# Kernel optimization log

Hardware: AMD Instinct MI355X
Metric: run time of the kernel (lower is better)

Reference implementation:

```python
"""Hybrid bidirectional encoder layer (Hymba-style parallel head groups).

One pre-RMSNorm mixer sub-layer with a residual connection:
  h = RMSNorm(x)
  [c_q | c_kv | k_rope | z_a | u | v | z_b] = h @ w_in   (one combined input projection)
  group A: multi-head latent attention (low-rank q and kv, decoupled rotary key, QK-norm),
           bidirectional dense softmax swept over 128-query blocks
  group B: chunked gMLP spatial gating, out = u * (W_s v + b) inside 128-position chunks
  each group: RMSNorm(out) * silu(gate)   (Mamba-style widened branch gate)
  y = x + concat(A, B) @ w_out

Inputs:  x (BATCH, SEQ, D_MODEL) float32, positions (BATCH, SEQ) int32, weights.
Output:  (BATCH, SEQ, D_MODEL).
"""
import math
import jax, jax.numpy as jnp
from jax import lax
import numpy as np

D_MODEL = 1024
BATCH = 4
SEQ = 4096
DEPTH = 1

A_HEADS = 8
A_V_DIM = 64
A_WIDTH = A_HEADS * A_V_DIM
QK_NOPE_DIM = 64
QK_ROPE_DIM = 32
QK_DIM = QK_NOPE_DIM + QK_ROPE_DIM
Q_LORA_RANK = 256
KV_LORA_RANK = 128
ROPE_THETA = 10000.0
Q_BLOCK = 128
B_HEADS = 8
B_HEAD_DIM = 64
B_WIDTH = B_HEADS * B_HEAD_DIM
CHUNK = 128
D_MIX = A_WIDTH + B_WIDTH

IN_SPLITS = (Q_LORA_RANK, KV_LORA_RANK, QK_ROPE_DIM, A_WIDTH, B_WIDTH, B_WIDTH, B_WIDTH)
D_IN = Q_LORA_RANK + KV_LORA_RANK + QK_ROPE_DIM + A_WIDTH + 3 * B_WIDTH
EPS = 1e-6


def rms_norm(x, g):
    xf = x.astype(jnp.float32)
    y = xf * lax.rsqrt(jnp.mean(xf * xf, axis=-1, keepdims=True) + EPS)
    return (y * g.astype(jnp.float32)).astype(x.dtype)


def rope_cos_sin(positions):
    inv_freq = 1.0 / (ROPE_THETA ** (jnp.arange(0, QK_ROPE_DIM, 2, dtype=jnp.float32) / QK_ROPE_DIM))
    ang = positions.astype(jnp.float32)[..., None] * inv_freq
    return jnp.cos(ang)[:, :, None, :], jnp.sin(ang)[:, :, None, :]


def apply_rope(t, cos, sin):
    tf = t.astype(jnp.float32)
    t1, t2 = jnp.split(tf, 2, axis=-1)
    out = jnp.concatenate([t1 * cos - t2 * sin, t2 * cos + t1 * sin], axis=-1)
    return out.astype(t.dtype)


def split_cols(t, sizes):
    offs = np.cumsum(sizes)[:-1].tolist()
    return jnp.split(t, offs, axis=-1)


def setup_inputs(seed: int = 0) -> dict:
    key = jax.random.key(seed)
    ks = jax.random.split(key, 18)
    f32 = jnp.float32
    x = jax.random.normal(ks[0], (BATCH, SEQ, D_MODEL), f32)
    offset = jax.random.randint(ks[1], (BATCH, 1), 0, 1024, dtype=jnp.int32)
    positions = (jnp.arange(SEQ, dtype=jnp.int32)[None, :] + offset).astype(jnp.int32)
    gain = lambda k, shape: 1.0 + 0.02 * jax.random.normal(k, shape, f32)
    return {
        "x": x,
        "positions": positions,
        "norm_in_g": gain(ks[2], (D_MODEL,)),
        "w_in": jax.random.normal(ks[3], (D_MODEL, D_IN), f32) * D_MODEL ** -0.5,
        "q_lora_g": gain(ks[4], (Q_LORA_RANK,)),
        "w_uq": jax.random.normal(ks[5], (Q_LORA_RANK, A_HEADS * QK_DIM), f32) * Q_LORA_RANK ** -0.5,
        "kv_lora_g": gain(ks[6], (KV_LORA_RANK,)),
        "w_ukv": jax.random.normal(ks[7], (KV_LORA_RANK, A_HEADS * (QK_NOPE_DIM + A_V_DIM)), f32) * KV_LORA_RANK ** -0.5,
        "q_head_g": gain(ks[8], (QK_DIM,)),
        "k_head_g": gain(ks[9], (QK_DIM,)),
        "v_gate_g": gain(ks[10], (B_HEADS, B_HEAD_DIM)),
        "w_s": jax.random.normal(ks[11], (B_HEADS, CHUNK, CHUNK), f32) * CHUNK ** -0.5,
        "b_s": 0.02 * jax.random.normal(ks[12], (B_HEADS, CHUNK), f32),
        "out_a_g": gain(ks[13], (A_WIDTH,)),
        "out_b_g": gain(ks[14], (B_WIDTH,)),
        "w_out": jax.random.normal(ks[15], (D_MIX, D_MODEL), f32) * D_MIX ** -0.5,
    }


def mla_group(c_q, c_kv, k_rope, cos, sin, q_lora_g, w_uq, kv_lora_g, w_ukv, q_head_g, k_head_g):
    B, S, _ = c_q.shape
    q = (rms_norm(c_q, q_lora_g) @ w_uq).reshape(B, S, A_HEADS, QK_DIM)
    q_nope, q_pe = q[..., :QK_NOPE_DIM], q[..., QK_NOPE_DIM:]
    q = jnp.concatenate([q_nope, apply_rope(q_pe, cos, sin)], axis=-1)
    kv = (rms_norm(c_kv, kv_lora_g) @ w_ukv).reshape(B, S, A_HEADS, QK_NOPE_DIM + A_V_DIM)
    k_nope, v = kv[..., :QK_NOPE_DIM], kv[..., QK_NOPE_DIM:]
    k_pe = apply_rope(k_rope[:, :, None, :], cos, sin)
    k = jnp.concatenate([k_nope, jnp.broadcast_to(k_pe, (B, S, A_HEADS, QK_ROPE_DIM))], axis=-1)
    q = rms_norm(q, q_head_g)
    k = rms_norm(k, k_head_g)
    q = jnp.transpose(q, (0, 2, 1, 3))
    k = jnp.transpose(k, (0, 2, 1, 3))
    v = jnp.transpose(v, (0, 2, 1, 3))
    scale = 1.0 / math.sqrt(QK_DIM)
    n_blk = S // Q_BLOCK
    q_blocks = jnp.moveaxis(q.reshape(B, A_HEADS, n_blk, Q_BLOCK, QK_DIM), 2, 0)

    def attend(qb):
        s = jnp.einsum("bhqd,bhkd->bhqk", qb, k).astype(jnp.float32) * scale
        p = jax.nn.softmax(s, axis=-1).astype(v.dtype)
        return jnp.einsum("bhqk,bhkd->bhqd", p, v)

    o = lax.map(attend, q_blocks)
    o = jnp.transpose(o, (1, 0, 3, 2, 4)).reshape(B, S, A_WIDTH)
    return o


def gmlp_group(u, v, v_gate_g, w_s, b_s):
    B, S, _ = u.shape
    n_chunk = S // CHUNK
    u = jax.nn.gelu(u)
    v = rms_norm(jax.nn.gelu(v).reshape(B, S, B_HEADS, B_HEAD_DIM), v_gate_g)
    v = v.reshape(B, n_chunk, CHUNK, B_HEADS, B_HEAD_DIM)
    sv = jnp.einsum("hij,bcjhd->bcihd", w_s, v) + jnp.transpose(b_s)[None, None, :, :, None]
    out = u.reshape(B, n_chunk, CHUNK, B_HEADS, B_HEAD_DIM) * sv
    return out.reshape(B, S, B_WIDTH)


def reference(x, positions, norm_in_g, w_in, q_lora_g, w_uq, kv_lora_g, w_ukv, q_head_g, k_head_g,
              v_gate_g, w_s, b_s, out_a_g, out_b_g, w_out):
    cos, sin = rope_cos_sin(positions)
    for _ in range(DEPTH):
        h = rms_norm(x, norm_in_g)
        proj = h @ w_in
        c_q, c_kv, k_rope, z_a, u, v, z_b = split_cols(proj, IN_SPLITS)
        o_a = mla_group(c_q, c_kv, k_rope, cos, sin, q_lora_g, w_uq, kv_lora_g, w_ukv, q_head_g, k_head_g)
        o_b = gmlp_group(u, v, v_gate_g, w_s, b_s)
        o_a = rms_norm(o_a, out_a_g) * jax.nn.silu(z_a)
        o_b = rms_norm(o_b, out_b_g) * jax.nn.silu(z_b)
        x = x + jnp.concatenate([o_a, o_b], axis=-1) @ w_out
    return x
```

## Files before the change

### kernel.hip

```cpp
#include <hip/hip_runtime.h>
#include <stdint.h>
#include <stdio.h>
#include <hip/hip_cooperative_groups.h>
namespace cg = cooperative_groups;

#define DI __device__ __forceinline__
#define LAS __attribute__((address_space(3)))
typedef unsigned short bf16_t;

constexpr int T = 16384, SEQ = 4096, NB = 4, DM = 1024, NH = 8, QK = 96, DV = 64;
constexpr int NP = 2048;
constexpr float EPS = 1e-6f;
constexpr float QSCALE = 0.10206207261596575f * 1.4426950408889634f;

constexpr size_t MiB = 1u << 20;
constexpr size_t WS_CTL = 0;
constexpr size_t WS_XB = 1 * MiB;
constexpr size_t WS_RSTDX = 33 * MiB;
constexpr size_t WS_COS = 34 * MiB;
constexpr size_t WS_SIN = 35 * MiB;
constexpr size_t WS_WINT = 36 * MiB;
constexpr size_t WS_WUQT = 41 * MiB;
constexpr size_t WS_WUKVT = 42 * MiB;
constexpr size_t WS_WOUTT = 43 * MiB;
constexpr size_t WS_WSB = 45 * MiB;
constexpr size_t WS_SSQA = 46 * MiB;
constexpr size_t WS_SSQB = 47 * MiB;
constexpr size_t WS_CQ = 48 * MiB;
constexpr size_t WS_CKV = 56 * MiB;
constexpr size_t WS_Z = 62 * MiB;
constexpr size_t WS_QIMG = 126 * MiB;
constexpr size_t WS_KIMG = 150 * MiB;
constexpr size_t WS_VIMG = 174 * MiB;
constexpr size_t WS_AMIX = 190 * MiB;
constexpr size_t WS_END = 222 * MiB;

DI float bf2f(bf16_t b) { return __uint_as_float(((unsigned)b) << 16); }
DI bf16_t f2bf(float f) { unsigned u = __float_as_uint(f); return (bf16_t)((u + 0x7fffu + ((u >> 16) & 1u)) >> 16); }
DI float gelu_tanh(float x) {
    const float y = x * (0.7978845608028654f + 0.035677408136300125f * x * x);
    return x * __builtin_amdgcn_rcpf(1.f + __builtin_amdgcn_exp2f(-2.885390081777927f * y));
}
DI float silu(float x) { return x * __builtin_amdgcn_rcpf(1.f + __builtin_amdgcn_exp2f(-1.4426950408889634f * x)); }
DI float rsqrt_fast(float x) { return __builtin_amdgcn_rsqf(x); }

DI size_t cq_idx(int t, int k) { return ((((size_t)(t >> 5) * 32 + (k >> 3)) * 32 + (t & 31)) << 3) + (k & 7); }
DI size_t ckv_idx(int t, int k) { return ((((size_t)(t >> 5) * 20 + (k >> 3)) * 32 + (t & 31)) << 3) + (k & 7); }
DI size_t qimg_idx(int bh, int s, int d) {
    const int qb = s >> 5, r = s & 31, kk = d >> 4, e = d & 15, h = (e >> 2) & 1, j = 4 * (e >> 3) + (e & 3);
    return (((((size_t)bh * 128 + qb) * 6 + kk) * 64 + (h * 32 + r)) << 3) + j;
}
DI size_t kimg_idx(int bh, int s, int d) {
    const int tile = s >> 6, c = (s >> 5) & 1, r = s & 31, kk = d >> 4, e = d & 15, h = (e >> 2) & 1, j = 4 * (e >> 3) + (e & 3);
    return ((((((size_t)bh * 64 + tile) * 6 + kk) * 2 + c) * 64 + (h * 32 + r)) << 3) + j;
}
DI size_t vimg_idx(int bh, int s, int d) {
    const int tile = s >> 6, kin = s & 63, c = kin >> 5, s2 = (kin >> 4) & 1, e = kin & 15, h = (e >> 2) & 1, j = 4 * (e >> 3) + (e & 3), dt = d >> 5, r = d & 31;
    return (((((((size_t)bh * 64 + tile) * 2 + c) * 2 + s2) * 2 + dt) * 64 + (h * 32 + r)) << 3) + j;
}

struct Ptrs {
    const float *x; const int* pos; const float *g_in, *w_in, *g_ql, *w_uq, *g_kvl, *w_ukv, *g_qh, *g_kh, *g_vg, *w_s, *b_s, *g_oa, *g_ob, *w_out;
    float* out; unsigned char* ws;
};

typedef float f32x4_t __attribute__((ext_vector_type(4)));
DI void p1_fused_q_a(const f32x4_t (&acc)[2][2][4][2], int pm, int wr, int wc, int fr, int fq, LAS unsigned char* lds, const Ptrs* pp);
DI void p1_fused_kv_a(const f32x4_t (&acc)[2][2][4][2], int pm, int wr, int wc, int fr, int fq, LAS unsigned char* lds, const Ptrs* pp);
DI void p1_fused_q_b(int pm, LAS unsigned char* lds, const Ptrs* pp, int wid, int lane);
DI void p1_fused_kv_b(int pm, LAS unsigned char* lds, const Ptrs* pp, int wid, int lane);
namespace pg8 {
#define PG8_LAS __attribute__((address_space(3)))
typedef short bf16x8 __attribute__((ext_vector_type(8)));
typedef float f32x4 __attribute__((ext_vector_type(4)));
typedef unsigned u32x4 __attribute__((ext_vector_type(4)));
constexpr int BM = 256, BK = 64, HALF = 128, HTB = HALF * BK * 2  , STAGE_BYTES = 8 * HTB, NXCD = 8, WGM = 8;

__host__ __device__ __forceinline__ int lds_byte(int r, int c) { const int st = (r >> 4) * 2 + (c >> 5), rr = r & 15, cc = c & 31, ob = rr * 64 + cc * 2; return st * 1024 + (ob ^ (((ob >> 9) & 1) << 5)); }
__host__ __device__ __forceinline__ void stage_rc(int b, int& R, int& C) { const int st = b / 1024, sb = b % 1024, swz = sb ^ (((sb >> 9) & 1) << 5); R = (st >> 1) * 16 + swz / 64; C = (st & 1) * 32 + (swz % 64) / 2; }
__host__ __device__ __forceinline__ int perm32(int rho) { const int n = rho >> 4, i = rho & 15; return 8 * (i >> 2) + 4 * n + (i & 3); }

struct Unit { int pm, pn; };
struct Gemm { const bf16_t* A; const bf16_t* Bt; int M, N, K; };

struct StaticOrder {
    int nM, nN, nwg, G, c;
    __host__ __device__ void init(int M, int N, int G_, int c_) { nM = M / BM; nN = N / BM; nwg = nM * nN; G = G_; c = c_; }
    __host__ __device__ bool next(int i, Unit& u) const {
        const long L = (long)i * G + c; if (L >= nwg) return false;
        int wgid = (int)L; { const int q = nwg / NXCD, r = nwg % NXCD, xcd = wgid % NXCD, off = wgid / NXCD; wgid = (xcd < r ? xcd * (q + 1) : r * (q + 1) + (xcd - r) * q) + off; }
        const int nig = WGM * nN, gid = wgid / nig, fm = gid * WGM, gsz = (nM - fm) < WGM ? (nM - fm) : WGM;
        u.pm = fm + ((wgid % nig) % gsz); u.pn = (wgid % nig) / gsz; return true;
    }
    __device__ __forceinline__ void a_ready(const Unit&) const {}
    __device__ __forceinline__ void done(const Unit&) const {}
};
__device__ __forceinline__ unsigned cvt_pk_bf16(float lo, float hi) { unsigned r; asm volatile("v_cvt_pk_bf16_f32 %0, %1, %2" : "=v"(r) : "v"(lo), "v"(hi)); return r; }

struct OneUnit { int pm, pn;
    __device__ __forceinline__ bool next(int i, Unit& u) const { if (i) return false; u.pm = pm; u.pn = pn; return true; }
    __device__ __forceinline__ void a_ready(const Unit&) const {}
    __device__ __forceinline__ void done(const Unit&) const {}
};
struct P1Order { StaticOrder S;
    __host__ __device__ void init(int M, int N, int G_, int c_) { S.init(M, N, G_, c_); }
    __host__ __device__ bool next(int i, Unit& u) const {
        if (i < 2) return S.next(i, u);
        if (i == 2 && S.c >= 128) { S.next(1, u); u.pn += 2; return true; }
        return false; }
    __device__ __forceinline__ void a_ready(const Unit&) const {}
    __device__ __forceinline__ void done(const Unit&) const {}
};
struct EpiProj {
    static constexpr bool PERM = true, AFTER_DRAIN = false, HAS_MID = false, FUSE_LAST = true; static constexpr int MID_T = -1;
    bf16_t *Z; const PG8_LAS float* rtab; const Ptrs* pp;
    __device__ __forceinline__ bool fused_unit(const Unit& u) const { return u.pn == 4 || u.pn == 5; }
    __device__ __forceinline__ void fused(const f32x4 (&acc)[2][2][4][2], const Unit& u, int wr, int wc, int fr, int fq, PG8_LAS unsigned char* lds, int wid, int lane) const {
        if (u.pn == 4) p1_fused_q_a(acc, u.pm, wr, wc, fr, fq, lds, pp); else p1_fused_kv_a(acc, u.pm, wr, wc, fr, fq, lds, pp);
        asm volatile("s_waitcnt lgkmcnt(0)\n\ts_barrier" ::: "memory");
        if (u.pn == 4) p1_fused_q_b(u.pm, lds, pp, wid, lane); else p1_fused_kv_b(u.pm, lds, pp, wid, lane); }
    __device__ __forceinline__ void mid(f32x4 (&)[2][2][4][2], int, int, PG8_LAS unsigned char*) const {}
    __device__ __forceinline__ void operator()(const f32x4 (&acc)[2][2][4][2], const Unit& u, int wr, int wc, int fr, int fq) const {
        const int row0 = u.pm * BM + wr * 64 + fr;
        const int zc = (u.pn < 4 ? 512 + u.pn * BM : u.pn < 8 ? u.pn * BM : (u.pn - 8) * BM);
        float rsv[2][4];
#pragma unroll
        for (int ai = 0; ai < 2; ++ai)
#pragma unroll
            for (int m = 0; m < 4; ++m) rsv[ai][m] = rtab[wr * 64 + fr + ai * HALF + m * 16];
#pragma unroll
        for (int ai = 0; ai < 2; ++ai)
#pragma unroll
            for (int m = 0; m < 4; ++m) { const int row = row0 + ai * HALF + m * 16; const float rs = rsv[ai][m];
#pragma unroll
                for (int bj = 0; bj < 2; ++bj) { const int lc = bj * HALF + wc * 32 + 8 * fq;
                    const f32x4 v0 = acc[ai][bj][m][0] * rs, v1 = acc[ai][bj][m][1] * rs;
                    u32x4 w; w.x = cvt_pk_bf16(v0[0], v0[1]); w.y = cvt_pk_bf16(v0[2], v0[3]); w.z = cvt_pk_bf16(v1[0], v1[1]); w.w = cvt_pk_bf16(v1[2], v1[3]);
                    *(u32x4*)(Z + (size_t)row * 2048 + zc + lc) = w; } }

    }
};
struct EpiOut {
    static constexpr bool PERM = false, AFTER_DRAIN = true, HAS_MID = true, FUSE_LAST = false; static constexpr int MID_T = 8;
    __device__ __forceinline__ bool fused_unit(const Unit&) const { return false; }
    __device__ __forceinline__ void fused(const f32x4 (&acc)[2][2][4][2], const Unit& u, int wr, int wc, int fr, int fq, PG8_LAS unsigned char* lds, int wid, int lane) const {
        typedef float nt4 __attribute__((ext_vector_type(4)));
        const PG8_LAS float* rstdb = (const PG8_LAS float*)(lds + STAGE_BYTES + 1024);
#pragma unroll
        for (int ai = 0; ai < 2; ++ai) {
            const size_t g0 = (size_t)(u.pm * BM + ai * HALF + wid * 16) * 1024 + u.pn * BM + 4 * lane;
            typedef unsigned nt2 __attribute__((ext_vector_type(2)));
            nt2 xv[16];
#pragma unroll
            for (int i = 0; i < 16; ++i) xv[i] = __builtin_nontemporal_load((const nt2*)(xb + g0 + (size_t)i * 1024));
#pragma unroll
            for (int m = 0; m < 4; ++m) { const int r = wr * 64 + m * 16 + fr; const float rb = rstdb[ai * HALF + r];
#pragma unroll
                for (int bj = 0; bj < 2; ++bj)
#pragma unroll
                    for (int n = 0; n < 2; ++n) { const int c = bj * 32 + wc * 8 + n * 4 + fq;
                        *(PG8_LAS f32x4*)(lds + r * 1024 + ((c ^ (r & 15)) << 4)) = acc[ai][bj][m][n] * rb; } }
            asm volatile("s_waitcnt lgkmcnt(0)\n\ts_barrier" ::: "memory");
#pragma unroll
            for (int i = 0; i < 16; ++i) { const f32x4 v = *(const PG8_LAS f32x4*)(lds + (wid * 16 + i) * 1024 + ((lane ^ i) << 4));
                const f32x4 xr = {__builtin_bit_cast(float, xv[i].x << 16), __builtin_bit_cast(float, xv[i].x & 0xffff0000u), __builtin_bit_cast(float, xv[i].y << 16), __builtin_bit_cast(float, xv[i].y & 0xffff0000u)};
                __builtin_nontemporal_store(xr + v, (nt4*)(out + g0 + (size_t)i * 1024)); }
            if (ai == 0) asm volatile("s_waitcnt lgkmcnt(0)\n\ts_barrier" ::: "memory");
        }
    }
    const float* x; float* out; PG8_LAS unsigned char* ldsb; const bf16_t* xb;
    __device__ __forceinline__ void mid(f32x4 (&acc)[2][2][4][2], int wr, int fr, PG8_LAS unsigned char* lds) const {
        const PG8_LAS float* ratio = (const PG8_LAS float*)(lds + STAGE_BYTES);
#pragma unroll
        for (int ai = 0; ai < 2; ++ai)
#pragma unroll
            for (int m = 0; m < 4; ++m) { const float r = ratio[ai * HALF + wr * 64 + m * 16 + fr];
#pragma unroll
                for (int bj = 0; bj < 2; ++bj)
#pragma unroll
                    for (int n = 0; n < 2; ++n) acc[ai][bj][m][n] = acc[ai][bj][m][n] * r; }
    }
    __device__ __forceinline__ void operator()(const f32x4 (&acc)[2][2][4][2], const Unit& u, int wr, int wc, int fr, int fq) const {
        const PG8_LAS float* rstdb = (const PG8_LAS float*)(ldsb + STAGE_BYTES + 1024);
        const int row0 = u.pm * BM + wr * 64 + fr, col0 = u.pn * BM + wc * 32 + 4 * fq;
#pragma unroll
        for (int ai = 0; ai < 2; ++ai) {
            f32x4 xv[4][2][2]; float rb[4];
#pragma unroll
            for (int m = 0; m < 4; ++m) { rb[m] = rstdb[ai * HALF + wr * 64 + m * 16 + fr]; const size_t off = (size_t)(row0 + ai * HALF + m * 16) * 1024 + col0;
#pragma unroll
                for (int bj = 0; bj < 2; ++bj)
#pragma unroll
                    for (int n = 0; n < 2; ++n) xv[m][bj][n] = __builtin_nontemporal_load((const f32x4*)(x + off + bj * HALF + n * 16)); }
#pragma unroll
            for (int m = 0; m < 4; ++m) { const size_t off = (size_t)(row0 + ai * HALF + m * 16) * 1024 + col0;
#pragma unroll
                for (int bj = 0; bj < 2; ++bj)
// ... 328 lines not shown
#pragma unroll
    for (int i = 0; i < 8; ++i) { const float a = acc[2][i], bb = acc[2][i + 8]; acc[2][i] = a * cs[i] - bb * sn[i]; acc[2][i + 8] = bb * cs[i] + a * sn[i]; }
    float sh = 0.f;
#pragma unroll
    for (int nt = 0; nt < 3; ++nt)
#pragma unroll
        for (int i = 0; i < 16; ++i) sh += acc[nt][i] * acc[nt][i];
    sh += __shfl_xor(sh, 32);
    const float rh = QSCALE * rsqrt_fast(sh * (1.f / 96.f) + EPS);
    uint4* dst = (uint4*)(p.ws + WS_QIMG) + ((size_t)(bh * 128 + qblk) * 6) * 64 + lane;
#pragma unroll
    for (int nt = 0; nt < 3; ++nt)
#pragma unroll
        for (int g = 0; g < 2; ++g) dst[(2 * nt + g) * 64] = pack8n(acc[nt], g, rh);
}
DI void kv_head(const Ptrs& p, const LAS unsigned char* wb, const bf16x8 (&cf)[8], const f32x16& kpe, float sspe, const float (&gk)[3][16], int bh, int tile, int c, int lane) {
    const int h = lane >> 5;
    f32x16 acc[2];
#pragma unroll
    for (int nt = 0; nt < 2; ++nt) {
#pragma unroll
        for (int i = 0; i < 16; ++i) acc[nt][i] = 0.f;
#pragma unroll
        for (int ks = 0; ks < 8; ++ks) acc[nt] = MFMA32(*(const LAS bf16x8*)(wb + (nt * 8 + ks) * 1024 + lane * 16), cf[ks], acc[nt]);
    }
    float sk = sspe;
#pragma unroll
    for (int nt = 0; nt < 2; ++nt)
#pragma unroll
        for (int i = 0; i < 16; ++i) sk += acc[nt][i] * acc[nt][i];
    sk += __shfl_xor(sk, 32);
    const float rk = rsqrt_fast(sk * (1.f / 96.f) + EPS);
    uint4* kd = (uint4*)(p.ws + WS_KIMG) + (size_t)(bh * 64 + tile) * 6 * 2 * 64 + c * 64 + lane;
#pragma unroll
    for (int nt = 0; nt < 2; ++nt)
#pragma unroll
        for (int g = 0; g < 2; ++g) kd[(2 * nt + g) * 128] = pack8(acc[nt], g, rk, gk[nt]);
#pragma unroll
    for (int g = 0; g < 2; ++g) kd[(4 + g) * 128] = pack8(kpe, g, rk, gk[2]);
    uint4* vd = (uint4*)(p.ws + WS_VIMG) + (size_t)(bh * 64 + tile) * 8 * 64 + c * 4 * 64 + lane;
#pragma unroll
    for (int dt = 0; dt < 2; ++dt) {
        f32x16 av;
#pragma unroll
        for (int i = 0; i < 16; ++i) av[i] = 0.f;
#pragma unroll
        for (int ks = 0; ks < 8; ++ks) av = MFMA32(cf[ks], *(const LAS bf16x8*)(wb + ((2 + dt) * 8 + ks) * 1024 + lane * 16), av);
#pragma unroll
        for (int s = 0; s < 2; ++s) { uint4 o; o.x = cvtpk(av[8 * s + 0], av[8 * s + 1]); o.y = cvtpk(av[8 * s + 2], av[8 * s + 3]); o.z = cvtpk(av[8 * s + 4], av[8 * s + 5]); o.w = cvtpk(av[8 * s + 6], av[8 * s + 7]);
            vd[(s * 2 + dt) * 64] = o; }
    }
}
DI uint4 pack8l(const f32x16& a, int g, float sc, const LAS float* G) {
    const f32x4_t g0 = *(const LAS f32x4_t*)(G + 16 * g), g1 = *(const LAS f32x4_t*)(G + 16 * g + 8);
    uint4 o; o.x = cvtpk(a[8 * g + 0] * sc * g0[0], a[8 * g + 1] * sc * g0[1]); o.y = cvtpk(a[8 * g + 2] * sc * g0[2], a[8 * g + 3] * sc * g0[3]);
    o.z = cvtpk(a[8 * g + 4] * sc * g1[0], a[8 * g + 5] * sc * g1[1]); o.w = cvtpk(a[8 * g + 6] * sc * g1[2], a[8 * g + 7] * sc * g1[3]); return o;
}
DI void kv_head_l(const Ptrs& p, const LAS unsigned char* wb, const bf16x8 (&cf)[8], const f32x16& kpe, float sspe, const LAS float* G, int bh, int tile, int c, int lane) {
    f32x16 acc[2];
#pragma unroll
    for (int nt = 0; nt < 2; ++nt) {
#pragma unroll
        for (int i = 0; i < 16; ++i) acc[nt][i] = 0.f;
#pragma unroll
        for (int ks = 0; ks < 8; ++ks) acc[nt] = MFMA32(*(const LAS bf16x8*)(wb + (nt * 8 + ks) * 1024 + lane * 16), cf[ks], acc[nt]);
    }
    float sk = sspe;
#pragma unroll
    for (int nt = 0; nt < 2; ++nt)
#pragma unroll
        for (int i = 0; i < 16; ++i) sk += acc[nt][i] * acc[nt][i];
    sk += __shfl_xor(sk, 32);
    const float rk = rsqrt_fast(sk * (1.f / 96.f) + EPS);
    uint4* kd = (uint4*)(p.ws + WS_KIMG) + (size_t)(bh * 64 + tile) * 6 * 2 * 64 + c * 64 + lane;
#pragma unroll
    for (int nt = 0; nt < 2; ++nt)
#pragma unroll
        for (int g = 0; g < 2; ++g) kd[(2 * nt + g) * 128] = pack8l(acc[nt], g, rk, G + 32 * nt);
#pragma unroll
    for (int g = 0; g < 2; ++g) kd[(4 + g) * 128] = pack8l(kpe, g, rk, G + 64);
    uint4* vd = (uint4*)(p.ws + WS_VIMG) + (size_t)(bh * 64 + tile) * 8 * 64 + c * 4 * 64 + lane;
#pragma unroll
    for (int dt = 0; dt < 2; ++dt) {
        f32x16 av;
#pragma unroll
        for (int i = 0; i < 16; ++i) av[i] = 0.f;
#pragma unroll
        for (int ks = 0; ks < 8; ++ks) av = MFMA32(cf[ks], *(const LAS bf16x8*)(wb + ((2 + dt) * 8 + ks) * 1024 + lane * 16), av);
#pragma unroll
        for (int s = 0; s < 2; ++s) { uint4 o; o.x = cvtpk(av[8 * s + 0], av[8 * s + 1]); o.y = cvtpk(av[8 * s + 2], av[8 * s + 3]); o.z = cvtpk(av[8 * s + 4], av[8 * s + 5]); o.w = cvtpk(av[8 * s + 6], av[8 * s + 7]);
            vd[(s * 2 + dt) * 64] = o; }
    }
}
template <bool DO_QKV, bool DO_GMLP>
DI void wg_item(LAS unsigned char* lds, const Ptrs& p, int tg, int hp, int wid, int lane) {
    const int r = lane & 31, h = lane >> 5;
    const unsigned lds0 = (unsigned)(uintptr_t)lds, ldsA = lds0, ldsB = lds0 + 65536;
    const LAS unsigned char* bufA = lds; const LAS unsigned char* bufB = lds + 65536;
    const unsigned char* WqF = p.ws + WS_WUQT; const unsigned char* WkvF = p.ws + WS_WUKVT; const unsigned char* WsF = p.ws + WS_WSB;
    const int hA = 2 * hp, tb = tg * 8 + wid, t = tb * 32 + r, b = t >> 12, s0 = (tb * 32) & 4095, qblk = s0 >> 5, tile = s0 >> 6, c = (s0 >> 5) & 1;
    if constexpr (DO_QKV) {
    const bf16_t* CQ = (const bf16_t*)(p.ws + WS_CQ);
    bf16x8 cf[16];
#pragma unroll
    for (int ks = 0; ks < 16; ++ks) cf[ks] = *(const bf16x8*)(CQ + (((size_t)(tb * 32 + 2 * ks + h) * 32 + r) << 3));
    float cs[8], sn[8];
    { const float* ct = (const float*)(p.ws + WS_COS) + t * 16; const float* st = (const float*)(p.ws + WS_SIN) + t * 16;
#pragma unroll
      for (int i = 0; i < 8; ++i) { cs[i] = ct[crow(i, h)]; sn[i] = st[crow(i, h)]; } }
    dma_copy<6>(WqF + (size_t)hA * 49152, ldsA, wid, lane);
    dma_copy<6>(WqF + (size_t)(hA + 1) * 49152, ldsB, wid, lane);
    float ss = 0.f;
#pragma unroll
    for (int ks = 0; ks < 16; ++ks) ss += frag_ssq(cf[ks]);
    ss += __shfl_xor(ss, 32);
    const float rq = rsqrt_fast(ss * (1.f / 256.f) + EPS);
    P2_BAR_V(6);
    q_head(p, bufA, cf, rq, cs, sn, b * 8 + hA, qblk, lane);
    P2_BAR_V(0);
    dma_copy<8>(WkvF + (size_t)hA * 32768, ldsA, wid, lane);
    q_head(p, bufB, cf, rq, cs, sn, b * 8 + hA + 1, qblk, lane);
    const bf16_t* CKV = (const bf16_t*)(p.ws + WS_CKV);
    bf16x8 kf[8]; float ssk = 0.f;
#pragma unroll
    for (int ks = 0; ks < 8; ++ks) { kf[ks] = *(const bf16x8*)(CKV + (((size_t)(tb * 20 + 2 * ks + h) * 32 + r) << 3)); ssk += frag_ssq(kf[ks]); }
    ssk += __shfl_xor(ssk, 32);
    const float rkv = rsqrt_fast(ssk * (1.f / 128.f) + EPS);
#pragma unroll
    for (int ks = 0; ks < 8; ++ks) kf[ks] = frag_scale(kf[ks], rkv);
    f32x16 kpe; float sspe = 0.f;
    {
        float kr[16];
#pragma unroll
        for (int g = 0; g < 4; ++g) { const uint2 w = *(const uint2*)(CKV + (((size_t)(tb * 20 + 16 + g) * 32 + r) << 3) + 4 * h);
            kr[4 * g + 0] = lo16(w.x); kr[4 * g + 1] = hi16(w.x); kr[4 * g + 2] = lo16(w.y); kr[4 * g + 3] = hi16(w.y); }
#pragma unroll
        for (int i = 0; i < 8; ++i) { const float a = kr[i], bb = kr[i + 8];
            kpe[i] = a * cs[i] - bb * sn[i]; kpe[i + 8] = bb * cs[i] + a * sn[i]; sspe += kpe[i] * kpe[i] + kpe[i + 8] * kpe[i + 8]; }
    }
    float gk[3][16];
#pragma unroll
    for (int nt = 0; nt < 3; ++nt)
#pragma unroll
        for (int i = 0; i < 16; ++i) gk[nt][i] = p.g_kh[32 * nt + crow(i, h)] * p.g_qh[32 * nt + crow(i, h)];
    P2_BAR_V(0);
    if constexpr (DO_GMLP) dma_copy<8>(WsF + (size_t)hA * 32768, ldsB, wid, lane);
    kv_head(p, bufA, kf, kpe, sspe, gk, b * 8 + hA, tile, c, lane);
    kv_head(p, bufA + 32768, kf, kpe, sspe, gk, b * 8 + hA + 1, tile, c, lane);
    P2_BAR_V(0);
    } else { if constexpr (DO_GMLP) dma_copy<8>(WsF + (size_t)hA * 32768, ldsB, wid, lane); }
    if constexpr (DO_GMLP) {
    const bf16_t* Z = (const bf16_t*)(p.ws + WS_Z);
    const int pair = wid >> 1, cl = pair >> 1, hl = pair & 1, hd = hA + hl, tc0 = (2 * tg + cl) * 128;
    uint2 uld[2][2][4], zld[2][2][4];
#pragma unroll
    for (int ii = 0; ii < 2; ++ii) { const bf16_t* zr = Z + (size_t)(tc0 + 32 * (2 * (wid & 1) + ii) + r) * 2048 + hd * 64 + 4 * h;
#pragma unroll
        for (int nt = 0; nt < 2; ++nt)
#pragma unroll
            for (int g = 0; g < 4; ++g) { uld[ii][nt][g] = *(const uint2*)(zr + 512 + 32 * nt + 8 * g); zld[ii][nt][g] = *(const uint2*)(zr + 1536 + 32 * nt + 8 * g); } }
    {
        const int j = 64 * (wid & 1) + lane;
        const uint4* srcv = (const uint4*)(Z + (size_t)(tc0 + j) * 2048 + 1024 + hd * 64);
        float gv[64]; float sg = 0.f;
#pragma unroll
        for (int c8 = 0; c8 < 8; ++c8) { const uint4 u = srcv[c8];
            gv[8 * c8 + 0] = gelu_tanh(lo16(u.x)); gv[8 * c8 + 1] = gelu_tanh(hi16(u.x)); gv[8 * c8 + 2] = gelu_tanh(lo16(u.y)); gv[8 * c8 + 3] = gelu_tanh(hi16(u.y));
            gv[8 * c8 + 4] = gelu_tanh(lo16(u.z)); gv[8 * c8 + 5] = gelu_tanh(hi16(u.z)); gv[8 * c8 + 6] = gelu_tanh(lo16(u.w)); gv[8 * c8 + 7] = gelu_tanh(hi16(u.w)); }
#pragma unroll
        for (int d = 0; d < 64; ++d) sg += gv[d] * gv[d];
        const float rv = rsqrt_fast(sg * (1.f / 64.f) + EPS);
        const float* gg = p.g_vg + hd * 64;
        LAS unsigned char* img = lds + pair * 16384;
#pragma unroll
        for (int c8 = 0; c8 < 8; ++c8) { u32x4v o;
            o.x = cvtpk(gv[8 * c8 + 0] * rv * gg[8 * c8 + 0], gv[8 * c8 + 1] * rv * gg[8 * c8 + 1]); o.y = cvtpk(gv[8 * c8 + 2] * rv * gg[8 * c8 + 2], gv[8 * c8 + 3] * rv * gg[8 * c8 + 3]);
            o.z = cvtpk(gv[8 * c8 + 4] * rv * gg[8 * c8 + 4], gv[8 * c8 + 5] * rv * gg[8 * c8 + 5]); o.w = cvtpk(gv[8 * c8 + 6] * rv * gg[8 * c8 + 6], gv[8 * c8 + 7] * rv * gg[8 * c8 + 7]);
            *(LAS u32x4v*)(img + (c8 >> 2) * 8192 + j * 64 + (c8 & 3) * 16) = o; }
    }
    P2_BAR_V(0);
    {
        bf16x8 vf[8][2];
        { const int q = (lane & 15) >> 2, pp = lane & 3, blk = (lane >> 4) & 1;
          const LAS unsigned char* base = bufA + pair * 16384 + (8 * h + q) * 64 + (16 * blk + 4 * pp) * 2;
#pragma unroll
          for (int ks = 0; ks < 8; ++ks)
#pragma unroll
              for (int nt = 0; nt < 2; ++nt) { const s16x4 lo = vtr(base + nt * 8192 + ks * 1024), hi = vtr(base + nt * 8192 + ks * 1024 + 256);
                  vf[ks][nt] = __builtin_shufflevector(lo, hi, 0, 1, 2, 3, 4, 5, 6, 7); } }
#pragma unroll
        for (int ii = 0; ii < 2; ++ii) { const int it = 2 * (wid & 1) + ii;
            f32x16 acc[2];
#pragma unroll
            for (int i = 0; i < 16; ++i) { acc[0][i] = 0.f; acc[1][i] = 0.f; }
            const LAS unsigned char* wsb = bufB + hl * 32768 + it * 8192 + lane * 16;
#pragma unroll
            for (int ks = 0; ks < 8; ++ks) { const bf16x8 wf = *(const LAS bf16x8*)(wsb + ks * 1024); acc[0] = MFMA32(vf[ks][0], wf, acc[0]); acc[1] = MFMA32(vf[ks][1], wf, acc[1]); }
            const int tt = tc0 + 32 * it + r; const float bs = p.b_s[hd * 128 + 32 * it + r];
            bf16_t* ar = (bf16_t*)(p.ws + WS_AMIX) + (size_t)tt * 1024 + 512 + hd * 64 + 4 * h;
            float sq = 0.f;
#pragma unroll
            for (int nt = 0; nt < 2; ++nt)
#pragma unroll
                for (int g = 0; g < 4; ++g) { const uint2 uu = uld[ii][nt][g], zz = zld[ii][nt][g];
                    const float uv[4] = {lo16(uu.x), hi16(uu.x), lo16(uu.y), hi16(uu.y)}, zv[4] = {lo16(zz.x), hi16(zz.x), lo16(zz.y), hi16(zz.y)}; float a[4];
#pragma unroll
                    for (int e = 0; e < 4; ++e) { const float o = gelu_tanh(uv[e]) * (acc[nt][4 * g + e] + bs); sq += o * o; a[e] = o * silu(zv[e]); }
                    uint2 w; w.x = cvtpk(a[0], a[1]); w.y = cvtpk(a[2], a[3]); *(uint2*)(ar + 32 * nt + 8 * g) = w; }
            sq += __shfl_xor(sq, 32);
            if (h == 0) ((float*)(p.ws + WS_SSQB))[(size_t)hd * T + tt] = sq;
        }
    }
    P2_BAR_V(0);
    }
}
#undef P2_BAR_V
}


typedef unsigned f_u32x2 __attribute__((ext_vector_type(2)));
#define F_BAR_V(N) asm volatile("s_waitcnt vmcnt(" #N ") lgkmcnt(0)\n\ts_barrier" ::: "memory")
#define F_BAR_L() asm volatile("s_waitcnt lgkmcnt(0)\n\ts_barrier" ::: "memory")
DI void p1_fused_q_a(const f32x4_t (&acc)[2][2][4][2], int pm, int wr, int wc, int fr, int fq, LAS unsigned char* lds, const Ptrs* pp) {
    using namespace p2;
    const Ptrs& p = *pp;
    const LAS float* rsx = (const LAS float*)(lds + 131072 + 4096 + 2048);
    LAS float* tab = (LAS float*)(lds + 131072);
#pragma unroll
    for (int ai = 0; ai < 2; ++ai)
#pragma unroll
        for (int m = 0; m < 4; ++m) {
            const int row = ai * 128 + wr * 64 + m * 16 + fr; const float rs = rsx[row]; float part = 0.f;
#pragma unroll
            for (int bj = 0; bj < 2; ++bj) { const f32x4_t v0 = acc[ai][bj][m][0] * rs, v1 = acc[ai][bj][m][1] * rs;
                part += (v0[0] * v0[0] + v0[1] * v0[1]) + (v0[2] * v0[2] + v0[3] * v0[3]) + (v1[0] * v1[0] + v1[1] * v1[1]) + (v1[2] * v1[2] + v1[3] * v1[3]);
                u32x4v w; w.x = cvtpk(v0[0], v0[1]); w.y = cvtpk(v0[2], v0[3]); w.z = cvtpk(v1[0], v1[1]); w.w = cvtpk(v1[2], v1[3]);
                const int chunk = 16 * bj + 4 * wc + fq;
                *(LAS u32x4v*)(lds + ((((row >> 5) * 16 + (chunk >> 1)) * 64 + (chunk & 1) * 32 + (row & 31)) << 4)) = w; }
            part += __shfl_xor(part, 16); part += __shfl_xor(part, 32);
            if (fq == 0) tab[row * 4 + wc] = part;
        }
}
DI void p1_fused_q_b(int pm, LAS unsigned char* lds, const Ptrs* pp, int wid, int lane) {
    using namespace p2;
    const Ptrs& p = *pp;
    const int r = lane & 31, h = lane >> 5;
    const LAS float* tab = (const LAS float*)(lds + 131072);
    bf16x8 cf[16];
#pragma unroll
    for (int ks = 0; ks < 16; ++ks) cf[ks] = *(const LAS bf16x8*)(lds + (((wid * 16 + ks) * 64 + lane) << 4));
    const int row = 32 * wid + r, t = pm * 256 + row, b = t >> 12, s0 = (pm * 256 + 32 * wid) & 4095, qblk = s0 >> 5;
    const float rq = rsqrt_fast((tab[row * 4] + tab[row * 4 + 1] + tab[row * 4 + 2] + tab[row * 4 + 3]) * (1.f / 256.f) + EPS);
    float cs[8], sn[8];
    { const float* ct = (const float*)(p.ws + WS_COS) + t * 16; const float* st = (const float*)(p.ws + WS_SIN) + t * 16;
#pragma unroll
      for (int i = 0; i < 8; ++i) { cs[i] = ct[crow(i, h)]; sn[i] = st[crow(i, h)]; } }
    F_BAR_L();
    const unsigned lds0 = (unsigned)(uintptr_t)lds, ldsA = lds0, ldsB = lds0 + 65536;
    const LAS unsigned char* bufA = lds; const LAS unsigned char* bufB = lds + 65536;
    const unsigned char* WqF = p.ws + WS_WUQT;
    dma_copy<6>(WqF, ldsA, wid, lane);
    dma_copy<6>(WqF + 49152, ldsB, wid, lane);
#pragma nounroll
    for (int hp = 0; hp < 4; ++hp) {
        F_BAR_V(6);
        q_head(p, bufA, cf, rq, cs, sn, b * 8 + 2 * hp, qblk, lane);
        F_BAR_V(0);
        if (hp < 3) dma_copy<6>(WqF + (size_t)(2 * hp + 2) * 49152, ldsA, wid, lane);
        q_head(p, bufB, cf, rq, cs, sn, b * 8 + 2 * hp + 1, qblk, lane);
        F_BAR_L();
        if (hp < 3) dma_copy<6>(WqF + (size_t)(2 * hp + 3) * 49152, ldsB, wid, lane);
    }
    F_BAR_V(0);
}
DI void p1_fused_kv_a(const f32x4_t (&acc)[2][2][4][2], int pm, int wr, int wc, int fr, int fq, LAS unsigned char* lds, const Ptrs* pp) {
    using namespace p2;
    const Ptrs& p = *pp;
    const LAS float* rsx = (const LAS float*)(lds + 131072 + 4096 + 2048);
    LAS float* tab = (LAS float*)(lds + 131072);
#pragma unroll
    for (int ai = 0; ai < 2; ++ai)
#pragma unroll
        for (int m = 0; m < 4; ++m) {
            const int row = ai * 128 + wr * 64 + m * 16 + fr; const float rs = rsx[row];
            { const f32x4_t v0 = acc[ai][0][m][0] * rs, v1 = acc[ai][0][m][1] * rs;
              float part = (v0[0] * v0[0] + v0[1] * v0[1]) + (v0[2] * v0[2] + v0[3] * v0[3]) + (v1[0] * v1[0] + v1[1] * v1[1]) + (v1[2] * v1[2] + v1[3] * v1[3]);
              u32x4v w; w.x = cvtpk(v0[0], v0[1]); w.y = cvtpk(v0[2], v0[3]); w.z = cvtpk(v1[0], v1[1]); w.w = cvtpk(v1[2], v1[3]);
              const int chunk = 4 * wc + fq;
              *(LAS u32x4v*)(lds + ((((row >> 5) * 8 + (chunk >> 1)) * 64 + (chunk & 1) * 32 + (row & 31)) << 4)) = w;
              part += __shfl_xor(part, 16); part += __shfl_xor(part, 32);
              if (fq == 0) tab[row * 4 + wc] = part; }
            if (wc == 0) { const f32x4_t v0 = acc[ai][1][m][0] * rs, v1 = acc[ai][1][m][1] * rs;
              u32x4v w; w.x = cvtpk(v0[0], v0[1]); w.y = cvtpk(v0[2], v0[3]); w.z = cvtpk(v1[0], v1[1]); w.w = cvtpk(v1[2], v1[3]);
              *(LAS u32x4v*)(lds + 65536 + ((((row >> 5) * 4 + fq) * 32 + (row & 31)) << 4)) = w; }
        }
}
DI void p1_fused_kv_b(int pm, LAS unsigned char* lds, const Ptrs* pp, int wid, int lane) {
    using namespace p2;
    const Ptrs& p = *pp;
    const int r = lane & 31, h = lane >> 5;
    LAS float* tab = (LAS float*)(lds + 131072);
    bf16x8 kf[8];
#pragma unroll
    for (int ks = 0; ks < 8; ++ks) kf[ks] = *(const LAS bf16x8*)(lds + (((wid * 8 + ks) * 64 + lane) << 4));
    const int row = 32 * wid + r, t = pm * 256 + row, b = t >> 12, s0 = (pm * 256 + 32 * wid) & 4095, tile = s0 >> 6, c = (s0 >> 5) & 1;
    const float rkv = rsqrt_fast((tab[row * 4] + tab[row * 4 + 1] + tab[row * 4 + 2] + tab[row * 4 + 3]) * (1.f / 128.f) + EPS);
#pragma unroll
    for (int ks = 0; ks < 8; ++ks) kf[ks] = frag_scale(kf[ks], rkv);
    f32x16 kpe; float sspe = 0.f;
    {
        float kr[16];
#pragma unroll
        for (int g = 0; g < 4; ++g) { const f_u32x2 w = *(const LAS f_u32x2*)(lds + 65536 + (((wid * 4 + g) * 32 + r) << 4) + 8 * h);
            kr[4 * g + 0] = lo16(w.x); kr[4 * g + 1] = hi16(w.x); kr[4 * g + 2] = lo16(w.y); kr[4 * g + 3] = hi16(w.y); }
        const float* ct = (const float*)(p.ws + WS_COS) + t * 16; const float* st = (const float*)(p.ws + WS_SIN) + t * 16;
#pragma unroll
        for (int i = 0; i < 8; ++i) { const float a = kr[i], bb = kr[i + 8], cc = ct[crow(i, h)], sv = st[crow(i, h)];
            kpe[i] = a * cc - bb * sv; kpe[i + 8] = bb * cc + a * sv; sspe += kpe[i] * kpe[i] + kpe[i + 8] * kpe[i + 8]; }
    }
    const float gprod = (wid == 0 && lane < 48) ? p.g_kh[lane] * p.g_qh[lane] : 0.f, gprod2 = (wid == 0 && lane < 48) ? p.g_kh[lane + 48] * p.g_qh[lane + 48] : 0.f;
    F_BAR_L();
    if (wid == 0 && lane < 48) { tab[lane] = gprod; tab[lane + 48] = gprod2; }
    const LAS float* G = tab + 4 * h;
    const unsigned lds0 = (unsigned)(uintptr_t)lds, ldsA = lds0, ldsB = lds0 + 65536;
    const LAS unsigned char* bufA = lds; const LAS unsigned char* bufB = lds + 65536;
    const unsigned char* WkvF = p.ws + WS_WUKVT;
    dma_copy<8>(WkvF, ldsA, wid, lane);
    dma_copy<8>(WkvF + 65536, ldsB, wid, lane);
#pragma nounroll
    for (int hq = 0; hq < 2; ++hq) {
        F_BAR_V(8);
        kv_head_l(p, bufA, kf, kpe, sspe, G, b * 8 + 4 * hq, tile, c, lane);
        kv_head_l(p, bufA + 32768, kf, kpe, sspe, G, b * 8 + 4 * hq + 1, tile, c, lane);
        F_BAR_V(0);
        if (hq == 0) dma_copy<8>(WkvF + 2 * 65536, ldsA, wid, lane);
        kv_head_l(p, bufB, kf, kpe, sspe, G, b * 8 + 4 * hq + 2, tile, c, lane);
        kv_head_l(p, bufB + 32768, kf, kpe, sspe, G, b * 8 + 4 * hq + 3, tile, c, lane);
        F_BAR_L();
        if (hq == 0) dma_copy<8>(WkvF + 3 * 65536, ldsB, wid, lane);
    }
    F_BAR_V(0);
}
#undef F_BAR_V
#undef F_BAR_L

#define FB_V(k)      (0x5EED0000u + (unsigned)(k))
#define FB_OK(f, k)  ((((f) & 0xFFFFF0FFu) - FB_V(k)) <= 1u)
#define FB_SPIN_CAP  (1u << 22)
__device__ __forceinline__ unsigned xb_ld(unsigned* p)              { return __hip_atomic_load(p, __ATOMIC_RELAXED, __HIP_MEMORY_SCOPE_AGENT); }
__device__ __forceinline__ void xb_st(unsigned* p, unsigned v)      { __hip_atomic_store(p, v, __ATOMIC_RELAXED, __HIP_MEMORY_SCOPE_AGENT); }
__device__ __forceinline__ unsigned xb_xcc_id() { return (unsigned)__builtin_amdgcn_s_getreg((3 << 11) | 20) & 0xFu; }
__device__ __forceinline__ void flag_barrier(unsigned* bar, volatile LAS unsigned* st, int k) {
    asm volatile("s_waitcnt vmcnt(0)" ::: "memory");
    __syncthreads();
    if (threadIdx.x < 64) {
        const unsigned lane = threadIdx.x, bx = blockIdx.x, x = xb_xcc_id();
        __builtin_amdgcn_s_waitcnt(0);
        if (lane == 0) xb_st(&bar[bx], FB_V(k) | (x << 8));
        unsigned f0, f1, f2, f3, sp = 0u, m; bool leader;
        if (k == 0) {
            for (;;) {
                f0 = xb_ld(&bar[lane]); f1 = xb_ld(&bar[64 + lane]); f2 = xb_ld(&bar[128 + lane]); f3 = xb_ld(&bar[192 + lane]);
                if (__all(FB_OK(f0, k) && FB_OK(f1, k) && FB_OK(f2, k) && FB_OK(f3, k))) break;
// ... 181 lines not shown
```

Measured before the change: 341.9 us.

## Coalesce gMLP loads and stores via LDS-staged accumulator transpose and packed math

Reorganizes the gMLP epilogue so each lane handles 8 contiguous bf16 elements across 8 rows: v/u/z global loads become 16-byte coalesced reads, and MFMA accumulators are staged through a swizzled LDS buffer so output writes to the mix buffer are 16-byte contiguous. The per-row v RMS reduction now uses shuffles across 8 lanes instead of one lane holding 64 values, cutting register pressure. gelu/silu are rewritten on 2-wide float vectors with FMA to allow packed math. It adds an extra barrier and LDS round-trip, and it reuses LDS that other data may occupy.

After: 340.1 us. Within noise of the previous version (-0.5%).

```diff
diff --git a/kernel.hip b/kernel.hip
--- a/kernel.hip
+++ b/kernel.hip
@@ -43,6 +43,16 @@
 }
 DI float silu(float x) { return x * __builtin_amdgcn_rcpf(1.f + __builtin_amdgcn_exp2f(-1.4426950408889634f * x)); }
 DI float rsqrt_fast(float x) { return __builtin_amdgcn_rsqf(x); }
+typedef float f2_t __attribute__((ext_vector_type(2)));
+DI f2_t gelu2(f2_t x) {
+    const f2_t y = x * __builtin_elementwise_fma(x * x, (f2_t)(-2.885390081777927f * 0.035677408136300125f), (f2_t)(-2.885390081777927f * 0.7978845608028654f));
+    f2_t e; e.x = __builtin_amdgcn_exp2f(y.x); e.y = __builtin_amdgcn_exp2f(y.y); e = e + 1.f;
+    f2_t r; r.x = __builtin_amdgcn_rcpf(e.x); r.y = __builtin_amdgcn_rcpf(e.y); return x * r; }
+DI f2_t silu2(f2_t x) {
+    const f2_t y = x * -1.4426950408889634f;
+    f2_t e; e.x = __builtin_amdgcn_exp2f(y.x); e.y = __builtin_amdgcn_exp2f(y.y); e = e + 1.f;
+    f2_t r; r.x = __builtin_amdgcn_rcpf(e.x); r.y = __builtin_amdgcn_rcpf(e.y); return x * r; }
+DI f2_t bf2x(unsigned w) { f2_t v; v.x = __uint_as_float(w << 16); v.y = __uint_as_float(w & 0xffff0000u); return v; }
 
 DI size_t cq_idx(int t, int k) { return ((((size_t)(t >> 5) * 32 + (k >> 3)) * 32 + (t & 31)) << 3) + (k & 7); }
 DI size_t ckv_idx(int t, int k) { return ((((size_t)(t >> 5) * 20 + (k >> 3)) * 32 + (t & 31)) << 3) + (k & 7); }
@@ -677,32 +687,34 @@
     if constexpr (DO_GMLP) {
     const bf16_t* Z = (const bf16_t*)(p.ws + WS_Z);
     const int pair = wid >> 1, cl = pair >> 1, hl = pair & 1, hd = hA + hl, tc0 = (2 * tg + cl) * 128;
-    uint2 uld[2][2][4], zld[2][2][4];
-#pragma unroll
-    for (int ii = 0; ii < 2; ++ii) { const bf16_t* zr = Z + (size_t)(tc0 + 32 * (2 * (wid & 1) + ii) + r) * 2048 + hd * 64 + 4 * h;
-#pragma unroll
-        for (int nt = 0; nt < 2; ++nt)
-#pragma unroll
-            for (int g = 0; g < 4; ++g) { uld[ii][nt][g] = *(const uint2*)(zr + 512 + 32 * nt + 8 * g); zld[ii][nt][g] = *(const uint2*)(zr + 1536 + 32 * nt + 8 * g); } }
+    const int rw = lane >> 3, c8 = lane & 7;
+    typedef unsigned u32x4g __attribute__((ext_vector_type(4)));
     {
-        const int j = 64 * (wid & 1) + lane;
-        const uint4* srcv = (const uint4*)(Z + (size_t)(tc0 + j) * 2048 + 1024 + hd * 64);
-        float gv[64]; float sg = 0.f;
-#pragma unroll
-        for (int c8 = 0; c8 < 8; ++c8) { const uint4 u = srcv[c8];
-            gv[8 * c8 + 0] = gelu_tanh(lo16(u.x)); gv[8 * c8 + 1] = gelu_tanh(hi16(u.x)); gv[8 * c8 + 2] = gelu_tanh(lo16(u.y)); gv[8 * c8 + 3] = gelu_tanh(hi16(u.y));
-            gv[8 * c8 + 4] = gelu_tanh(lo16(u.z)); gv[8 * c8 + 5] = gelu_tanh(hi16(u.z)); gv[8 * c8 + 6] = gelu_tanh(lo16(u.w)); gv[8 * c8 + 7] = gelu_tanh(hi16(u.w)); }
-#pragma unroll
-        for (int d = 0; d < 64; ++d) sg += gv[d] * gv[d];
-        const float rv = rsqrt_fast(sg * (1.f / 64.f) + EPS);
-        const float* gg = p.g_vg + hd * 64;
-        LAS unsigned char* img = lds + pair * 16384;
-#pragma unroll
-        for (int c8 = 0; c8 < 8; ++c8) { u32x4v o;
-            o.x = cvtpk(gv[8 * c8 + 0] * rv * gg[8 * c8 + 0], gv[8 * c8 + 1] * rv * gg[8 * c8 + 1]); o.y = cvtpk(gv[8 * c8 + 2] * rv * gg[8 * c8 + 2], gv[8 * c8 + 3] * rv * gg[8 * c8 + 3]);
-            o.z = cvtpk(gv[8 * c8 + 4] * rv * gg[8 * c8 + 4], gv[8 * c8 + 5] * rv * gg[8 * c8 + 5]); o.w = cvtpk(gv[8 * c8 + 6] * rv * gg[8 * c8 + 6], gv[8 * c8 + 7] * rv * gg[8 * c8 + 7]);
-            *(LAS u32x4v*)(img + (c8 >> 2) * 8192 + j * 64 + (c8 & 3) * 16) = o; }
-    }
+        const int j0 = 64 * (wid & 1);
+        u32x4g vraw[8];
+#pragma unroll
+        for (int i = 0; i < 8; ++i) vraw[i] = *(const u32x4g*)(Z + (size_t)(tc0 + j0 + 8 * i + rw) * 2048 + 1024 + hd * 64 + 8 * c8);
+        f2_t gg[4];
+#pragma unroll
+        for (int e = 0; e < 4; ++e) { gg[e].x = p.g_vg[hd * 64 + 8 * c8 + 2 * e]; gg[e].y = p.g_vg[hd * 64 + 8 * c8 + 2 * e + 1]; }
+        LAS unsigned char* img = lds + pair * 16384 + (c8 >> 2) * 8192 + (c8 & 3) * 16;
+#pragma unroll
+        for (int i = 0; i < 8; ++i) { const u32x4g u = vraw[i];
+            const f2_t g0 = gelu2(bf2x(u.x)), g1 = gelu2(bf2x(u.y)), g2 = gelu2(bf2x(u.z)), g3 = gelu2(bf2x(u.w));
+            const f2_t s2 = __builtin_elementwise_fma(g3, g3, __builtin_elementwise_fma(g2, g2, __builtin_elementwise_fma(g1, g1, g0 * g0)));
+            float sg = s2.x + s2.y;
+            sg += __shfl_xor(sg, 1); sg += __shfl_xor(sg, 2); sg += __shfl_xor(sg, 4);
+            const float rv = rsqrt_fast(sg * (1.f / 64.f) + EPS);
+            const f2_t o0 = g0 * (gg[0] * rv), o1 = g1 * (gg[1] * rv), o2 = g2 * (gg[2] * rv), o3 = g3 * (gg[3] * rv);
+            u32x4v o; o.x = cvtpk(o0.x, o0.y); o.y = cvtpk(o1.x, o1.y); o.z = cvtpk(o2.x, o2.y); o.w = cvtpk(o3.x, o3.y);
+            *(LAS u32x4v*)(img + (j0 + 8 * i + rw) * 64) = o; }
+    }
+    u32x4g uld[2][4], zld[2][4];
+#pragma unroll
+    for (int ii = 0; ii < 2; ++ii)
+#pragma unroll
+        for (int q = 0; q < 4; ++q) { const bf16_t* zr = Z + (size_t)(tc0 + 32 * (2 * (wid & 1) + ii) + 8 * q + rw) * 2048 + hd * 64 + 8 * c8;
+            uld[ii][q] = *(const u32x4g*)(zr + 512); zld[ii][q] = *(const u32x4g*)(zr + 1536); }
     P2_BAR_V(0);
     {
         bf16x8 vf[8][2];
@@ -713,6 +725,8 @@
 #pragma unroll
               for (int nt = 0; nt < 2; ++nt) { const s16x4 lo = vtr(base + nt * 8192 + ks * 1024), hi = vtr(base + nt * 8192 + ks * 1024 + 256);
                   vf[ks][nt] = __builtin_shufflevector(lo, hi, 0, 1, 2, 3, 4, 5, 6, 7); } }
+        asm volatile("s_waitcnt lgkmcnt(0)\n\ts_barrier" ::: "memory");
+        LAS unsigned char* stg = lds + wid * 8192;
 #pragma unroll
         for (int ii = 0; ii < 2; ++ii) { const int it = 2 * (wid & 1) + ii;
             f32x16 acc[2];
@@ -721,19 +735,26 @@
             const LAS unsigned char* wsb = bufB + hl * 32768 + it * 8192 + lane * 16;
 #pragma unroll
             for (int ks = 0; ks < 8; ++ks) { const bf16x8 wf = *(const LAS bf16x8*)(wsb + ks * 1024); acc[0] = MFMA32(vf[ks][0], wf, acc[0]); acc[1] = MFMA32(vf[ks][1], wf, acc[1]); }
-            const int tt = tc0 + 32 * it + r; const float bs = p.b_s[hd * 128 + 32 * it + r];
-            bf16_t* ar = (bf16_t*)(p.ws + WS_AMIX) + (size_t)tt * 1024 + 512 + hd * 64 + 4 * h;
-            float sq = 0.f;
 #pragma unroll
             for (int nt = 0; nt < 2; ++nt)
 #pragma unroll
-                for (int g = 0; g < 4; ++g) { const uint2 uu = uld[ii][nt][g], zz = zld[ii][nt][g];
-                    const float uv[4] = {lo16(uu.x), hi16(uu.x), lo16(uu.y), hi16(uu.y)}, zv[4] = {lo16(zz.x), hi16(zz.x), lo16(zz.y), hi16(zz.y)}; float a[4];
-#pragma unroll
-                    for (int e = 0; e < 4; ++e) { const float o = gelu_tanh(uv[e]) * (acc[nt][4 * g + e] + bs); sq += o * o; a[e] = o * silu(zv[e]); }
-                    uint2 w; w.x = cvtpk(a[0], a[1]); w.y = cvtpk(a[2], a[3]); *(uint2*)(ar + 32 * nt + 8 * g) = w; }
-            sq += __shfl_xor(sq, 32);
-            if (h == 0) ((float*)(p.ws + WS_SSQB))[(size_t)hd * T + tt] = sq;
+                for (int g = 0; g < 4; ++g) { const f32x4_t v4 = {acc[nt][4 * g + 0], acc[nt][4 * g + 1], acc[nt][4 * g + 2], acc[nt][4 * g + 3]};
+                    *(LAS f32x4_t*)(stg + r * 256 + (((8 * nt + 2 * g + h) ^ (r & 15)) << 4)) = v4; }
+            asm volatile("s_waitcnt lgkmcnt(0)" ::: "memory");
+#pragma unroll
+            for (int q = 0; q < 4; ++q) { const int tl = 8 * q + rw, tt = tc0 + 32 * it + tl; const float bs = p.b_s[hd * 128 + 32 * it + tl];
+                const f32x4_t m0 = *(const LAS f32x4_t*)(stg + tl * 256 + (((2 * c8) ^ (tl & 15)) << 4)), m1 = *(const LAS f32x4_t*)(stg + tl * 256 + (((2 * c8 + 1) ^ (tl & 15)) << 4));
+                const u32x4g uu = uld[ii][q], zz = zld[ii][q];
+                const f2_t mm[4] = {{m0[0], m0[1]}, {m0[2], m0[3]}, {m1[0], m1[1]}, {m1[2], m1[3]}};
+                const unsigned uw[4] = {uu.x, uu.y, uu.z, uu.w}, zw[4] = {zz.x, zz.y, zz.z, zz.w};
+                f2_t a[4], sq2 = {0.f, 0.f};
+#pragma unroll
+                for (int e = 0; e < 4; ++e) { const f2_t o = gelu2(bf2x(uw[e])) * (mm[e] + bs); sq2 = __builtin_elementwise_fma(o, o, sq2); a[e] = o * silu2(bf2x(zw[e])); }
+                float sq = sq2.x + sq2.y;
+                sq += __shfl_xor(sq, 1); sq += __shfl_xor(sq, 2); sq += __shfl_xor(sq, 4);
+                u32x4g w; w.x = cvtpk(a[0].x, a[0].y); w.y = cvtpk(a[1].x, a[1].y); w.z = cvtpk(a[2].x, a[2].y); w.w = cvtpk(a[3].x, a[3].y);
+                *(u32x4g*)((bf16_t*)(p.ws + WS_AMIX) + (size_t)tt * 1024 + 512 + hd * 64 + 8 * c8) = w;
+                if (c8 == 0) ((float*)(p.ws + WS_SSQB))[(size_t)hd * T + tt] = sq; }
         }
     }
     P2_BAR_V(0);
```
